# Optimization experiments

Measured on AMD Instinct MI355X. Metric: run time of the kernel, lower is better.

The kernel has to match this reference:

```python
import jax, jax.numpy as jnp
from jax import lax
import numpy as np

D_MODEL = 1024
BATCH = 4
SEQ = 8192
DEPTH = 1
DEC_BATCH = 8
DEC_SEQ = 32
PAST_LEN = 4096

CHUNK = 64
N_META = 16
Q_BLOCK = 128
META_PAD = Q_BLOCK - N_META
RET_HEADS = 4
RET_QK_DIM = D_MODEL // 8
RET_V_DIM = D_MODEL // 4
RET_QK_W = RET_HEADS * RET_QK_DIM
RET_V_W = RET_HEADS * RET_V_DIM
FOX_HEADS = 8
FOX_DIM = D_MODEL // 8
FOX_W = FOX_HEADS * FOX_DIM
D_FF = 4 * D_MODEL
ROPE_BASE = 10000.0
EPS = 1e-6
NEG_INF = -1e30
IN_SIZES = (RET_QK_W, RET_QK_W, RET_V_W, RET_V_W, FOX_W, FOX_W, FOX_W, FOX_HEADS, D_MODEL, D_MODEL)
IN_W = 2 * RET_QK_W + 2 * RET_V_W + 3 * FOX_W + FOX_HEADS + 2 * D_MODEL


def rmsnorm(x, g):
    xf = x.astype(jnp.float32)
    y = xf * lax.rsqrt(jnp.mean(xf * xf, axis=-1, keepdims=True) + EPS)
    return (y * g.astype(jnp.float32)).astype(x.dtype)


def rotary(x, pos):
    half = x.shape[-1] // 2
    inv = ROPE_BASE ** (-jnp.arange(half, dtype=jnp.float32) / half)
    ang = pos.astype(jnp.float32)[:, None] * inv[None, :]
    cos = jnp.cos(ang)[:, None, :]
    sin = jnp.sin(ang)[:, None, :]
    xf = x.astype(jnp.float32)
    x1, x2 = xf[..., :half], xf[..., half:]
    return jnp.concatenate([x1 * cos - x2 * sin, x2 * cos + x1 * sin], axis=-1).astype(x.dtype)


def retention_log_decay():
    return jnp.log(1.0 - 2.0 ** (-5.0 - jnp.arange(RET_HEADS, dtype=jnp.float32)))


def retention_block(q, k, v, state, log_gamma):
    c_len = q.shape[2]
    n = jnp.arange(c_len, dtype=jnp.float32)
    lg = log_gamma[:, None]
    diff = n[:, None] - n[None, :]
    decay = jnp.where(diff >= 0, jnp.exp(lg[..., None] * jnp.maximum(diff, 0.0)), 0.0)
    qf, kf, vf = q.astype(jnp.float32), k.astype(jnp.float32), v.astype(jnp.float32)
    scores = jnp.einsum('bhnd,bhmd->bhnm', qf, kf) * decay
    inner = jnp.einsum('bhnm,bhmv->bhnv', scores, vf)
    cross = jnp.einsum('bhnd,bhdv->bhnv', qf * jnp.exp(lg * (n + 1.0))[..., None], state)
    new_state = jnp.exp(lg * c_len)[..., None] * state + jnp.einsum(
        'bhmd,bhmv->bhdv', kf * jnp.exp(lg * (c_len - 1.0 - n))[..., None], vf)
    return inner + cross, new_state


def retention_out(y, rg, gn_g):
    y = jnp.swapaxes(y, 1, 2)
    b, t = y.shape[0], y.shape[1]
    yc = y - jnp.mean(y, axis=-1, keepdims=True)
    yn = yc * lax.rsqrt(jnp.mean(yc * yc, axis=-1, keepdims=True) + EPS)
    yn = yn.reshape(b, t, RET_V_W) * gn_g.astype(jnp.float32)
    return (jax.nn.silu(rg.astype(jnp.float32)) * yn).astype(rg.dtype)


def fox_attend(q, k, v, cq, ck, allowed):
    s = jnp.einsum('bhqd,bhkd->bhqk', q.astype(jnp.float32), k.astype(jnp.float32)) * (FOX_DIM ** -0.5)
    s = s + cq[..., :, None] - ck[..., None, :]
    s = jnp.where(allowed, s, NEG_INF)
    p = jax.nn.softmax(s, axis=-1)
    return jnp.einsum('bhqk,bhkd->bhqd', p, v.astype(jnp.float32))


def project_in(h, pos, norm1_g, w_in, b_forget, q_norm_g, k_norm_g):
    b, t, _ = h.shape
    xn = rmsnorm(h, norm1_g)
    z = jnp.einsum('btd,de->bte', xn, w_in)
    cuts = [int(c) for c in np.cumsum(IN_SIZES)[:-1]]
    rq, rk, rv, rg, fq, fk, fv, ff, ga, gb = jnp.split(z, cuts, axis=-1)
    rq = rotary(rq.reshape(b, t, RET_HEADS, RET_QK_DIM), pos)
    rk = rotary(rk.reshape(b, t, RET_HEADS, RET_QK_DIM), pos) * (RET_QK_DIM ** -0.5)
    rv = rv.reshape(b, t, RET_HEADS, RET_V_DIM)
    fq = rmsnorm(fq.reshape(b, t, FOX_HEADS, FOX_DIM), q_norm_g)
    fk = rmsnorm(fk.reshape(b, t, FOX_HEADS, FOX_DIM), k_norm_g)
    fv = fv.reshape(b, t, FOX_HEADS, FOX_DIM)
    logf = jax.nn.log_sigmoid(ff.astype(jnp.float32) + b_forget.astype(jnp.float32))
    return rq, rk, rv, rg, fq, fk, fv, logf, ga, gb


def merge_and_mlp(h, ret_o, fox_o, ga, gb, w_ret_out, w_fox_out, w_o, norm2_g, w_ff1, w_ff2):
    m = jax.nn.sigmoid(ga) * (ret_o @ w_ret_out) + jax.nn.sigmoid(gb) * (fox_o @ w_fox_out)
    h = h + m @ w_o
    u = jax.nn.relu(rmsnorm(h, norm2_g) @ w_ff1)
    return h + (u * u) @ w_ff2


def prompt_layer(h, pos, valid, lw):
    (norm1_g, w_in, b_forget, q_norm_g, k_norm_g, ret_gn_g,
     w_ret_out, w_fox_out, w_o, norm2_g, w_ff1, w_ff2) = lw
    b, l_len, _ = h.shape
    rq, rk, rv, rg, fq, fk, fv, logf, ga, gb = project_in(h, pos, norm1_g, w_in, b_forget, q_norm_g, k_norm_g)
    rk = rk * valid[None, :, None, None].astype(rk.dtype)
    n_chunks = l_len // CHUNK
    log_gamma = retention_log_decay()

    def to_chunks(a):
        return a.reshape(b, n_chunks, CHUNK, a.shape[2], a.shape[3]).transpose(1, 0, 3, 2, 4)

    def step(state, qkv):
        q_c, k_c, v_c = qkv
        o_c, state = retention_block(q_c, k_c, v_c, state, log_gamma)
        return state, o_c

    s0 = jnp.zeros((b, RET_HEADS, RET_QK_DIM, RET_V_DIM), jnp.float32)
    s_fin, o = lax.scan(step, s0, (to_chunks(rq), to_chunks(rk), to_chunks(rv)))
    o = o.transpose(1, 2, 0, 3, 4).reshape(b, RET_HEADS, l_len, RET_V_DIM)
    ret_o = retention_out(o, rg, ret_gn_g)
    logf = jnp.where(valid[None, :, None], logf, 0.0)
    c = jnp.cumsum(logf, axis=1).transpose(0, 2, 1)
    qh, kh, vh = fq.transpose(0, 2, 1, 3), fk.transpose(0, 2, 1, 3), fv.transpose(0, 2, 1, 3)
    n_blocks = l_len // Q_BLOCK
    qb = qh.reshape(b, FOX_HEADS, n_blocks, Q_BLOCK, FOX_DIM).transpose(2, 0, 1, 3, 4)
    cb = c.reshape(b, FOX_HEADS, n_blocks, Q_BLOCK).transpose(2, 0, 1, 3)
    kpos = jnp.arange(l_len)

    def attend_block(args):
        q_i, c_i, blk = args
        qpos = blk * Q_BLOCK + jnp.arange(Q_BLOCK)
        allowed = (kpos[None, :] <= qpos[:, None]) & valid[None, :]
        return fox_attend(q_i, kh, vh, c_i, c, allowed)

    ob = lax.map(attend_block, (qb, cb, jnp.arange(n_blocks)))
    fox_o = ob.transpose(1, 0, 3, 2, 4).reshape(b, l_len, FOX_W).astype(h.dtype)
    h = merge_and_mlp(h, ret_o, fox_o, ga, gb, w_ret_out, w_fox_out, w_o, norm2_g, w_ff1, w_ff2)
    return h, s_fin, fk[:, META_PAD:], fv[:, META_PAD:], logf[:, META_PAD:]


def sample_layer(h, state, cache_k, cache_v, cache_logf, lw):
    (norm1_g, w_in, b_forget, q_norm_g, k_norm_g, ret_gn_g,
     w_ret_out, w_fox_out, w_o, norm2_g, w_ff1, w_ff2) = lw
    b, t, _ = h.shape
    past = cache_k.shape[1]
    pos = past + jnp.arange(t)
    rq, rk, rv, rg, fq, fk, fv, logf, ga, gb = project_in(h, pos, norm1_g, w_in, b_forget, q_norm_g, k_norm_g)
    o, s_new = retention_block(rq.transpose(0, 2, 1, 3), rk.transpose(0, 2, 1, 3), rv.transpose(0, 2, 1, 3),
                               state.astype(jnp.float32), retention_log_decay())
    ret_o = retention_out(o, rg, ret_gn_g)
    k_all = jnp.concatenate([cache_k.astype(fk.dtype), fk], axis=1).transpose(0, 2, 1, 3)
    v_all = jnp.concatenate([cache_v.astype(fv.dtype), fv], axis=1).transpose(0, 2, 1, 3)
    c = jnp.cumsum(jnp.concatenate([cache_logf.astype(jnp.float32), logf], axis=1), axis=1).transpose(0, 2, 1)
    allowed = jnp.arange(past + t)[None, :] <= (past + jnp.arange(t))[:, None]
    fo = fox_attend(fq.transpose(0, 2, 1, 3), k_all, v_all, c[..., past:], c, allowed)
    fox_o = fo.transpose(0, 2, 1, 3).reshape(b, t, FOX_W).astype(h.dtype)
    h = merge_and_mlp(h, ret_o, fox_o, ga, gb, w_ret_out, w_fox_out, w_o, norm2_g, w_ff1, w_ff2)
    return h, s_new.astype(state.dtype), fk, fv, logf


def setup_inputs(seed: int = 0) -> dict:
    key = jax.random.key(seed)
    ks = jax.random.split(key, 20)
    nrm = jax.random.normal
    x_prompt = nrm(ks[0], (BATCH, SEQ, D_MODEL), jnp.float32)
    x_sample = nrm(ks[1], (DEC_BATCH, DEC_SEQ, D_MODEL), jnp.float32)
    state_ret = 0.3 * nrm(ks[2], (DEPTH, DEC_BATCH, RET_HEADS, RET_QK_DIM, RET_V_DIM), jnp.float32)
    cache_fox_k = nrm(ks[3], (DEPTH, DEC_BATCH, PAST_LEN, FOX_HEADS, FOX_DIM), jnp.float32)
    cache_fox_v = nrm(ks[4], (DEPTH, DEC_BATCH, PAST_LEN, FOX_HEADS, FOX_DIM), jnp.float32)
    b_forget = jnp.linspace(1.0, 5.0, FOX_HEADS, dtype=jnp.float32)[None, :] + 0.1 * nrm(ks[5], (DEPTH, FOX_HEADS), jnp.float32)
    cache_fox_logf = jax.nn.log_sigmoid(
        b_forget[:, None, None, :] + 0.5 * nrm(ks[6], (DEPTH, DEC_BATCH, PAST_LEN, FOX_HEADS), jnp.float32))
    meta_tokens = nrm(ks[7], (N_META, D_MODEL), jnp.float32)
    norm1_g = 1.0 + 0.02 * nrm(ks[8], (DEPTH, D_MODEL), jnp.float32)
    w_in = nrm(ks[9], (DEPTH, D_MODEL, IN_W), jnp.float32) * D_MODEL ** -0.5
    q_norm_g = 1.0 + 0.02 * nrm(ks[10], (DEPTH, FOX_DIM), jnp.float32)
    k_norm_g = 1.0 + 0.02 * nrm(ks[11], (DEPTH, FOX_DIM), jnp.float32)
    ret_gn_g = 1.0 + 0.02 * nrm(ks[12], (DEPTH, RET_V_W), jnp.float32)
    w_ret_out = nrm(ks[13], (DEPTH, RET_V_W, D_MODEL), jnp.float32) * RET_V_W ** -0.5
    w_fox_out = nrm(ks[14], (DEPTH, FOX_W, D_MODEL), jnp.float32) * FOX_W ** -0.5
    w_o = nrm(ks[15], (DEPTH, D_MODEL, D_MODEL), jnp.float32) * D_MODEL ** -0.5
    norm2_g = 1.0 + 0.02 * nrm(ks[16], (DEPTH, D_MODEL), jnp.float32)
    w_ff1 = nrm(ks[17], (DEPTH, D_MODEL, D_FF), jnp.float32) * D_MODEL ** -0.5
    w_ff2 = nrm(ks[18], (DEPTH, D_FF, D_MODEL), jnp.float32) * D_FF ** -0.5
    return {"x_prompt": x_prompt, "x_sample": x_sample, "state_ret": state_ret,
            "cache_fox_k": cache_fox_k, "cache_fox_v": cache_fox_v, "cache_fox_logf": cache_fox_logf,
            "meta_tokens": meta_tokens, "norm1_g": norm1_g, "w_in": w_in, "b_forget": b_forget,
            "q_norm_g": q_norm_g, "k_norm_g": k_norm_g, "ret_gn_g": ret_gn_g,
            "w_ret_out": w_ret_out, "w_fox_out": w_fox_out, "w_o": w_o, "norm2_g": norm2_g,
            "w_ff1": w_ff1, "w_ff2": w_ff2}
# ... rest of the reference not shown
```

## Files before the change

kernel.hip:

```cpp
#include <hip/hip_runtime.h>
#include <hip/hip_cooperative_groups.h>
#include <cstdio>
#include <cstdint>
namespace cg = cooperative_groups;

#ifndef MULTI_LAUNCH
#define MULTI_LAUNCH 0
#endif

typedef short bf16x8 __attribute__((ext_vector_type(8)));
typedef short s16x4 __attribute__((ext_vector_type(4)));
typedef float f32x16 __attribute__((ext_vector_type(16)));
typedef float f32x4 __attribute__((ext_vector_type(4)));
typedef float f32x2 __attribute__((ext_vector_type(2)));
typedef unsigned u32x4 __attribute__((ext_vector_type(4)));
typedef unsigned u32x2 __attribute__((ext_vector_type(2)));
typedef __bf16 bf2_t __attribute__((ext_vector_type(2)));
typedef unsigned short bf16_t;
#define DI __device__ __forceinline__
#define MFMA(a, b, c) __builtin_amdgcn_mfma_f32_32x32x16_bf16((a), (b), (c), 0, 0, 0)

constexpr int D = 1024, LP = 8320, OFF = 128, VAL0 = 112, MPR = 33280, MT = 33536, INW = 8200, DFF = 4096;
constexpr int NTM = MT / 256;
constexpr float EPS = 1e-6f, LOG2E = 1.4426950408889634f;
constexpr float ATT_SC = 0.08838834764831845f * 1.4426950408889634f;
constexpr int LDS_BYTES = 163840;

constexpr size_t SZ_ACT = (size_t)MT * 1024 * 2;
constexpr size_t WS_CTL = 0;
constexpr size_t WS_XN = 4096;
constexpr size_t WS_WIN = WS_XN + SZ_ACT;
constexpr size_t WS_WRET = WS_WIN + (size_t)8192 * 1024 * 2;
constexpr size_t WS_WFOX = WS_WRET + 2097152;
constexpr size_t WS_WO = WS_WFOX + 2097152;
constexpr size_t WS_WFF1 = WS_WO + 2097152;
constexpr size_t WS_WFF2 = WS_WFF1 + 8388608;
constexpr size_t WS_RQ = WS_WFF2 + 8388608;
constexpr size_t WS_RK = WS_RQ + SZ_ACT / 2;
constexpr size_t WS_RV = WS_RK + SZ_ACT / 2;
constexpr size_t WS_RG = WS_RV + SZ_ACT;
constexpr size_t WS_FQ = WS_RG + SZ_ACT;
constexpr size_t WS_FK = WS_FQ + SZ_ACT;
constexpr size_t WS_VT = WS_FK + SZ_ACT;
constexpr size_t WS_LOGF = WS_VT + (size_t)4 * 8 * 128 * LP * 2;
constexpr size_t WS_NCKP = WS_LOGF + (size_t)MT * 8 * 4;
constexpr size_t WS_NCKS = WS_NCKP + (size_t)32 * LP * 4;
constexpr size_t WS_ROPE = WS_NCKS + (size_t)64 * 4128 * 4;
constexpr size_t WS_SSQ = WS_ROPE + (size_t)LP * 64 * 8;
constexpr size_t WS_GAS = WS_SSQ + (size_t)MT * 8 * 4;
constexpr size_t WS_GBS = WS_GAS + 524288;
constexpr size_t WS_SSQS = WS_GBS + 524288;
constexpr size_t WS_END = WS_SSQS + 32768;
constexpr size_t WS_TG = WS_XN;
constexpr size_t WS_M = WS_RV;
constexpr size_t WS_A2 = WS_FK;
constexpr size_t WS_U = WS_RQ;
static_assert(WS_END <= (size_t)512 * 1024 * 1024, "workspace too large");
static_assert(WS_U + (size_t)MT * 4096 * 2 == WS_FK, "U alias");

constexpr size_t O_Y = 0, O_YS = 33554432, O_PST = O_YS + 262144, O_PK = O_PST + 524288, O_PV = O_PK + 33619968, O_PLF = O_PV + 33619968,
                 O_SST = O_PLF + 262656, O_SK = O_SST + 1048576, O_SV = O_SK + 262144, O_SLF = O_SV + 262144;

struct Params {
    const float* x_prompt; const float* x_sample; const float* state_ret; const float* cache_k; const float* cache_v; const float* cache_logf;
    const float* meta; const float* norm1_g; const float* w_in; const float* b_forget; const float* q_norm_g; const float* k_norm_g; const float* ret_gn_g;
    const float* w_ret_out; const float* w_fox_out; const float* w_o; const float* norm2_g; const float* w_ff1; const float* w_ff2;
    float* out; unsigned char* ws; int ph_lo, ph_hi, coop, pad;
};

DI unsigned pk2(float a, float b) { f32x2 v = {a, b}; bf2_t r = __builtin_convertvector(v, bf2_t); return __builtin_bit_cast(unsigned, r); }
DI bf16_t f2bf(float a) { return (bf16_t)(pk2(a, 0.f) & 0xffffu); }
DI float bflo(unsigned u) { return __uint_as_float(u << 16); }
DI float bfhi(unsigned u) { return __uint_as_float(u & 0xffff0000u); }
DI float bf2f(bf16_t u) { return __uint_as_float(((unsigned)u) << 16); }
DI int crow(int i, int h) { return (i & 3) + 8 * (i >> 2) + 4 * h; }
DI float ex2(float x) { return __builtin_amdgcn_exp2f(x); }
DI float frcp(float x) { return __builtin_amdgcn_rcpf(x); }
DI float frsq(float x) { return __builtin_amdgcn_rsqf(x); }
DI bf16x8 pack8(const f32x16& x, int s) {
    u32x4 p; p.x = pk2(x[8 * s], x[8 * s + 1]); p.y = pk2(x[8 * s + 2], x[8 * s + 3]); p.z = pk2(x[8 * s + 4], x[8 * s + 5]); p.w = pk2(x[8 * s + 6], x[8 * s + 7]);
    return __builtin_bit_cast(bf16x8, p);
}
DI bf16x8 cat4(s16x4 lo, s16x4 hi) { return __builtin_shufflevector(lo, hi, 0, 1, 2, 3, 4, 5, 6, 7); }
DI float wave_sum(float v) {
#pragma unroll
    for (int o = 1; o < 64; o <<= 1) v += __shfl_xor(v, o);
    return v;
}
DI float half_sum32(float v) {
#pragma unroll
    for (int o = 1; o < 32; o <<= 1) v += __shfl_xor(v, o);
    return v;
}
DI void decode_row(int r, int& samp, int& b, int& p) {
    if (r < MPR) { samp = 0; b = r / LP; p = r - b * LP; } else { samp = 1; const int s = r - MPR; b = s >> 5; p = s & 31; }
}
DI int opaque_tid() { int t = threadIdx.x; asm volatile("" : "+v"(t)); return t; }
DI f32x16 zero16() { f32x16 z; for (int i = 0; i < 16; ++i) z[i] = 0.f; return z; }

DI void p0_rows(const Params& P, unsigned char* lds) {
    float* wffT = (float*)lds;
    const int t = opaque_tid();
#pragma unroll
    for (int i = 0; i < 16; ++i) { const int idx = t + 512 * i; const int c = idx >> 3, h = idx & 7; wffT[h * 1024 + c] = P.w_in[(size_t)c * INW + 6144 + h]; }
    __syncthreads();
    const int lane = t & 63, wave = t >> 6;
    bf16_t* XN = (bf16_t*)(P.ws + WS_XN); float* LOGF = (float*)(P.ws + WS_LOGF);
    for (int r = blockIdx.x * 8 + wave; r < MT; r += gridDim.x * 8) {
        int samp, b, p; decode_row(r, samp, b, p);
        const float* src = nullptr;
        if (samp) src = P.x_sample + (size_t)(r - MPR) * D;
        else if (p >= OFF) src = P.x_prompt + ((size_t)b * 8192 + (p - OFF)) * D;
        else if (p >= VAL0) src = P.meta + (size_t)(p - VAL0) * D;
        f32x4 v[4]; float ss = 0.f;
#pragma unroll
        for (int j = 0; j < 4; ++j) {
            if (src) v[j] = *(const f32x4*)(src + 4 * lane + 256 * j); else v[j] = (f32x4){0.f, 0.f, 0.f, 0.f};
            ss += v[j].x * v[j].x + v[j].y * v[j].y + v[j].z * v[j].z + v[j].w * v[j].w;
        }
        ss = wave_sum(ss);
        const float rstd = frsq(ss * (1.f / 1024.f) + EPS);
        float dot[8];
#pragma unroll
        for (int h = 0; h < 8; ++h) dot[h] = 0.f;
#pragma unroll
        for (int j = 0; j < 4; ++j) {
            const f32x4 g = *(const f32x4*)(P.norm1_g + 4 * lane + 256 * j);
            v[j] = v[j] * rstd * g;
            u32x2 o; o.x = pk2(v[j].x, v[j].y); o.y = pk2(v[j].z, v[j].w);
            *(u32x2*)(XN + (size_t)r * D + 4 * lane + 256 * j) = o;
#pragma unroll
            for (int h = 0; h < 8; ++h) { const f32x4 w = *(const f32x4*)(wffT + h * 1024 + 4 * lane + 256 * j); dot[h] += v[j].x * w.x + v[j].y * w.y + v[j].z * w.z + v[j].w * w.w; }
        }
#pragma unroll
        for (int h = 0; h < 8; ++h) dot[h] = wave_sum(dot[h]);
        float mine = dot[0];
#pragma unroll
        for (int h = 1; h < 8; ++h) mine = (lane == h) ? dot[h] : mine;
        if (lane < 8) {
            const float vv = mine + P.b_forget[lane];
            float lf = fminf(vv, 0.f) - log1pf(__expf(-fabsf(vv)));
            if (!samp && p < VAL0) lf = 0.f;
            LOGF[(size_t)r * 8 + lane] = lf;
            if (samp) P.out[O_SLF + (size_t)(r - MPR) * 8 + lane] = lf;
            else if (p >= VAL0) P.out[O_PLF + ((size_t)b * 8208 + (p - VAL0)) * 8 + lane] = lf;
        }
    }
    __syncthreads();
}

DI void transpose_item(const float* W, int ldw, int col0, int K, bf16_t* WT, int n0, int k0, float* tile) {
    const int t = opaque_tid(); const int nn = t & 63, kb = t >> 6;
#pragma unroll
    for (int i = 0; i < 8; ++i) { const int kk = kb + 8 * i; tile[kk * 65 + nn] = W[(size_t)(k0 + kk) * ldw + col0 + nn]; }
    __syncthreads();
    const int n = t >> 3, kc = t & 7;
    float f[8];
#pragma unroll
    for (int e = 0; e < 8; ++e) f[e] = tile[(8 * kc + e) * 65 + n];
    u32x4 o; o.x = pk2(f[0], f[1]); o.y = pk2(f[2], f[3]); o.z = pk2(f[4], f[5]); o.w = pk2(f[6], f[7]);
    *(u32x4*)(WT + (size_t)(n0 + n) * K + k0 + 8 * kc) = o;
    __syncthreads();
}

DI void p0_weights(const Params& P, unsigned char* lds) {
    float* tile = (float*)lds;
    constexpr int I0 = 16 * 128, I1 = 256, I4 = 16 * 64, I5 = 64 * 16;
    constexpr int NIT = I0 + 3 * I1 + I4 + I5;
    for (int it = blockIdx.x; it < NIT; it += gridDim.x) {
        int r = it;
        if (r < I0) { const int kt = r / 128, nt = r % 128; const int n0 = nt * 64; transpose_item(P.w_in, INW, n0 + (n0 >= 6144 ? 8 : 0), 1024, (bf16_t*)(P.ws + WS_WIN), n0, kt * 64, tile); continue; } r -= I0;
        if (r < I1) { transpose_item(P.w_ret_out, 1024, (r % 16) * 64, 1024, (bf16_t*)(P.ws + WS_WRET), (r % 16) * 64, (r / 16) * 64, tile); continue; } r -= I1;
        if (r < I1) { transpose_item(P.w_fox_out, 1024, (r % 16) * 64, 1024, (bf16_t*)(P.ws + WS_WFOX), (r % 16) * 64, (r / 16) * 64, tile); continue; } r -= I1;
        if (r < I1) { transpose_item(P.w_o, 1024, (r % 16) * 64, 1024, (bf16_t*)(P.ws + WS_WO), (r % 16) * 64, (r / 16) * 64, tile); continue; } r -= I1;
        if (r < I4) { transpose_item(P.w_ff1, 4096, (r % 64) * 64, 1024, (bf16_t*)(P.ws + WS_WFF1), (r % 64) * 64, (r / 64) * 64, tile); continue; } r -= I4;
        transpose_item(P.w_ff2, 1024, (r % 16) * 64, 4096, (bf16_t*)(P.ws + WS_WFF2), (r % 16) * 64, (r / 16) * 64, tile);
    }
}

DI void p0_misc(const Params& P) {
    f32x2* ROPE = (f32x2*)(P.ws + WS_ROPE);
    for (int idx = blockIdx.x * 512 + threadIdx.x; idx < LP * 64; idx += gridDim.x * 512) {
        const int pp = idx >> 6, c = idx & 63;
        const float pos = (float)(pp - 128);
        const float inv = exp2f(-(float)c * (13.287712379549449f / 64.f));
        const float ang = pos * inv;
        double td = (double)ang * 0.15915494309189535; td -= __builtin_rint(td);
        const float tf = (float)td;
        f32x2 cs; cs.x = __builtin_amdgcn_cosf(tf); cs.y = __builtin_amdgcn_sinf(tf);
        ROPE[idx] = cs;
    }
}

#define AS_GLOBAL __attribute__((address_space(1)))
#define AS_LDS __attribute__((address_space(3)))
DI void dma16(const void* g, unsigned char* l) { __builtin_amdgcn_global_load_lds((const AS_GLOBAL unsigned*)g, (AS_LDS unsigned*)l, 16, 0, 0); }
template <int NBW>
DI void gemm_mainloop(f32x16 (&acc)[2][NBW], const bf16_t* A, size_t lda, int m0, const bf16_t* Bt, size_t ldb, int n0, int K, unsigned char* lds, bool pre = false, bool only_issue = false) {
    constexpr int STAGE = 65536, BOFF = 32768;
    const int t = opaque_tid(), w = t >> 6, lane = t & 63, r = lane & 31, hh = lane >> 5, wm = w >> 1, wn = w & 1;
    const int drow = w * 8 + (lane >> 3);
    const int lchunk = (lane & 7) ^ ((drow >> 1) & 7);
    const bf16_t* ap = A + (size_t)(m0 + drow) * lda + lchunk * 8;
    const bf16_t* bp = Bt + (size_t)n0 * ldb + lchunk * 8;
    size_t bro[NBW];
#pragma unroll
    for (int j = 0; j < NBW; ++j) {
        const int rho = 64 * j + drow; const int wnh = rho / (32 * NBW), wi = rho % (32 * NBW);
        bro[j] = (size_t)(wnh * 32 * NBW + NBW * (wi & 31) + (wi >> 5)) * ldb;
    }
    unsigned char* ldst = lds + w * 1024 + lane * 16;
#define GEMM_ISSUE(KT, ST) do { const int k1_ = (KT) << 6; unsigned char* d_ = ldst + (ST) * STAGE; \
        _Pragma("unroll") for (int j_ = 0; j_ < 4; ++j_) dma16(ap + (size_t)(64 * j_) * lda + k1_, d_ + j_ * 8192); \
        _Pragma("unroll") for (int j_ = 0; j_ < NBW; ++j_) dma16(bp + bro[j_] + k1_, d_ + BOFF + j_ * 8192); } while (0)
    if (!pre) GEMM_ISSUE(0, 0);
    if (only_issue) return;
    __syncthreads();
    const int nk = K >> 6;
    const int xr = (r >> 1) & 7;
    int xo[4];
#pragma unroll
    for (int s = 0; s < 4; ++s) xo[s] = ((2 * s + hh) ^ xr) << 4;
    const int aofs = (wm * 64 + r) * 128;
    const int bofs = BOFF + (wn * 32 * NBW + r) * 128;
#pragma unroll 1
    for (int kt = 0; kt < nk; ++kt) {
        const unsigned char* st = lds + (kt & 1) * STAGE;
#pragma unroll
        for (int s = 0; s < 4; ++s) {
            if (s == 1 && kt + 1 < nk) GEMM_ISSUE(kt + 1, (kt + 1) & 1);
            bf16x8 a[2], b[NBW];
#pragma unroll
            for (int mb = 0; mb < 2; ++mb) a[mb] = *(const bf16x8*)(st + aofs + mb * 4096 + xo[s]);
#pragma unroll
            for (int nb = 0; nb < NBW; ++nb) b[nb] = *(const bf16x8*)(st + bofs + nb * 4096 + xo[s]);
#pragma unroll
            for (int mb = 0; mb < 2; ++mb)
#pragma unroll
                for (int nb = 0; nb < NBW; ++nb) acc[mb][nb] = MFMA(a[mb], b[nb], acc[mb][nb]);
        }
        __syncthreads();
    }
#undef GEMM_ISSUE
}

DI void epi_p1(const Params& P, f32x16 (&acc)[2][4], int m0, int n0) {
    const int t = opaque_tid(), w = t >> 6, lane = t & 63, r = lane & 31, hh = lane >> 5, wm = w >> 1, wn = w & 1;
    const int seg = (n0 + wn * 128) >> 7;
    unsigned char* ws = P.ws; float* out = P.out;
    const int rbase = m0 + wm * 64 + 4 * hh;
    const int c4 = 4 * r;
    if (seg < 8) {
        const bool isk = seg >= 4; const int head = seg & 3;
        bf16_t* dst = (bf16_t*)(ws + (isk ? WS_RK : WS_RQ)); const float scl = isk ? 0.08838834764831845f : 1.f;
        const float* rope = (const float*)(ws + WS_ROPE);
        const float sgn = (r < 16) ? -1.f : 1.f; const int f4 = 4 * (r & 15);
#pragma unroll
        for (int mb = 0; mb < 2; ++mb)
#pragma unroll
            for (int g = 0; g < 4; ++g) {
                const int rowb = rbase + mb * 32 + 8 * g; int samp, b, p0; decode_row(rowb, samp, b, p0);
                const int ridx0 = samp ? 4224 + p0 : p0;
#pragma unroll
                for (int e = 0; e < 4; ++e) {
                    const int i = 4 * g + e; const size_t row = rowb + e;
                    const f32x4 cs0 = *(const f32x4*)(rope + ((size_t)(ridx0 + e) * 64 + f4) * 2), cs1 = *(const f32x4*)(rope + ((size_t)(ridx0 + e) * 64 + f4) * 2 + 4);
                    const float cc[4] = {cs0.x, cs0.z, cs1.x, cs1.z}, sn[4] = {cs0.y, cs0.w, cs1.y, cs1.w};
                    float o[4];
#pragma unroll
                    for (int nb = 0; nb < 4; ++nb) { const float v = acc[mb][nb][i]; const float pv = __shfl_xor(v, 16); o[nb] = (v * cc[nb] + sgn * pv * sn[nb]) * scl; }
                    u32x2 ov; ov.x = pk2(o[0], o[1]); ov.y = pk2(o[2], o[3]);
                    __builtin_nontemporal_store(ov, (u32x2*)(dst + row * 512 + head * 128 + c4));
                }
            }
    } else if (seg < 24) {
        bf16_t* dst = (bf16_t*)(ws + (seg < 16 ? WS_RV : WS_RG)); const int cb = (seg & 7) * 128 + c4;
#pragma unroll
        for (int mb = 0; mb < 2; ++mb)
#pragma unroll
            for (int i = 0; i < 16; ++i) {
                const size_t row = rbase + mb * 32 + (i & 3) + 8 * (i >> 2);
                u32x2 ov; ov.x = pk2(acc[mb][0][i], acc[mb][1][i]); ov.y = pk2(acc[mb][2][i], acc[mb][3][i]);
                __builtin_nontemporal_store(ov, (u32x2*)(dst + row * 1024 + cb));
            }
    } else if (seg < 40) {
        const bool isk = seg >= 32; const int head = seg & 7;
        const f32x4 gv = *(const f32x4*)((isk ? P.k_norm_g : P.q_norm_g) + c4);
        bf16_t* dst = (bf16_t*)(ws + (isk ? WS_FK : WS_FQ));
#pragma unroll
        for (int mb = 0; mb < 2; ++mb)
#pragma unroll
            for (int g = 0; g < 4; ++g) {
                const int rowb = rbase + mb * 32 + 8 * g; int samp, b, p0; decode_row(rowb, samp, b, p0);
#pragma unroll
                for (int e = 0; e < 4; ++e) {
                    const int i = 4 * g + e; const size_t row = rowb + e; const int p = p0 + e;
                    float ss = 0.f;
#pragma unroll
                    for (int nb = 0; nb < 4; ++nb) ss += acc[mb][nb][i] * acc[mb][nb][i];
                    ss = half_sum32(ss);
                    const float rstd = frsq(ss * (1.f / 128.f) + EPS);
                    f32x4 y; y.x = acc[mb][0][i] * rstd * gv.x; y.y = acc[mb][1][i] * rstd * gv.y; y.z = acc[mb][2][i] * rstd * gv.z; y.w = acc[mb][3][i] * rstd * gv.w;
                    u32x2 ov; ov.x = pk2(y.x, y.y); ov.y = pk2(y.z, y.w);
                    __builtin_nontemporal_store(ov, (u32x2*)(dst + row * 1024 + head * 128 + c4));
                    if (isk) {
                        if (samp) __builtin_nontemporal_store(y, (f32x4*)(out + O_SK + ((size_t)(b * 32 + p) * 8 + head) * 128 + c4));
                        else if (p >= VAL0) __builtin_nontemporal_store(y, (f32x4*)(out + O_PK + (((size_t)b * 8208 + (p - VAL0)) * 8 + head) * 128 + c4));
                    }
                }
            }
    } else if (seg < 48) {
        const int head = seg & 7; bf16_t* VT = (bf16_t*)(ws + WS_VT);
#pragma unroll
        for (int mb = 0; mb < 2; ++mb)
#pragma unroll
            for (int g = 0; g < 4; ++g) {
                const int rowb = rbase + mb * 32 + 8 * g; int samp, b, p0; decode_row(rowb, samp, b, p0);
#pragma unroll
                for (int e = 0; e < 4; ++e) {
                    const int i = 4 * g + e; const int p = p0 + e;
                    f32x4 y; y.x = acc[mb][0][i]; y.y = acc[mb][1][i]; y.z = acc[mb][2][i]; y.w = acc[mb][3][i];
                    if (samp) __builtin_nontemporal_store(y, (f32x4*)(out + O_SV + ((size_t)(b * 32 + p) * 8 + head) * 128 + c4));
                    else if (p >= VAL0) __builtin_nontemporal_store(y, (f32x4*)(out + O_PV + (((size_t)b * 8208 + (p - VAL0)) * 8 + head) * 128 + c4));
                }
                if (!samp) {
#pragma unroll
                    for (int nb = 0; nb < 4; ++nb) {
                        u32x2 o; o.x = pk2(acc[mb][nb][4 * g], acc[mb][nb][4 * g + 1]); o.y = pk2(acc[mb][nb][4 * g + 2], acc[mb][nb][4 * g + 3]);
                        *(u32x2*)(VT + ((size_t)((b * 8 + head) * 128 + c4 + nb)) * LP + p0) = o;
                    }
                }
            }
    } else {
        const bool isb = seg >= 56; const int cb = (seg & 7) * 128 + c4;
        bf16_t* dp = (bf16_t*)out + (isb ? (size_t)33554432 : 0);
        bf16_t* dsm = (bf16_t*)(ws + (isb ? WS_GBS : WS_GAS));
#pragma unroll
        for (int mb = 0; mb < 2; ++mb)
#pragma unroll
            for (int g = 0; g < 4; ++g) {
                const int rowb = rbase + mb * 32 + 8 * g; int samp, b, p0; decode_row(rowb, samp, b, p0);
#pragma unroll
                for (int e = 0; e < 4; ++e) {
                    const int i = 4 * g + e; const int p = p0 + e;
                    bf16_t* d = nullptr;
                    if (samp) d = dsm + (size_t)(b * 32 + p) * 1024; else if (p >= OFF) d = dp + ((size_t)b * 8192 + (p - OFF)) * 1024;
                    if (d) {
                        float s[4];
#pragma unroll
                        for (int nb = 0; nb < 4; ++nb) s[nb] = frcp(1.f + ex2(-LOG2E * acc[mb][nb][i]));
                        u32x2 ov; ov.x = pk2(s[0], s[1]); ov.y = pk2(s[2], s[3]);
                        __builtin_nontemporal_store(ov, (u32x2*)(d + cb));
                    }
                }
            }
// ... 500 lines not shown
            for (int j = 0; j < 26; ++j) { const int p = 130 * lane + 26 * bt + j; run += (double)v[j]; nck[p] = (p < VAL0) ? -1e30f : -(float)run; }
        }
    } else {
        const int s = seq - 32, sb = s >> 3, h = s & 7;
        const float* cl = P.cache_logf + (size_t)sb * 4096 * 8 + h;
        float* nck = (float*)(P.ws + WS_NCKS) + (size_t)s * 4128;
        double loc = 0.0;
#pragma unroll 1
        for (int bt = 0; bt < 4; ++bt) {
            float v[16];
#pragma unroll
            for (int j = 0; j < 16; ++j) v[j] = cl[(size_t)(64 * lane + 16 * bt + j) * 8];
#pragma unroll
            for (int j = 0; j < 16; ++j) loc += (double)v[j];
        }
        const double inc = wave_incl_scan(loc, lane);
        double run = inc - loc;
#pragma unroll 1
        for (int bt = 0; bt < 4; ++bt) {
            float v[16];
#pragma unroll
            for (int j = 0; j < 16; ++j) v[j] = cl[(size_t)(64 * lane + 16 * bt + j) * 8];
#pragma unroll
            for (int j = 0; j < 16; ++j) { const int p = 64 * lane + 16 * bt + j; run += (double)v[j]; nck[p] = -(float)run; }
        }
        const double tot = __shfl(inc, 63);
        const float* lf = (const float*)(P.ws + WS_LOGF) + ((size_t)MPR + sb * 32) * 8 + h;
        const double mine = (lane < 32) ? (double)lf[(size_t)lane * 8] : 0.0;
        const double inc2 = wave_incl_scan(mine, lane);
        if (lane < 32) nck[4096 + lane] = -(float)(tot + inc2);
    }
}

DI void phase_p2(const Params& P, unsigned char* lds) {
    constexpr int NRET = 192, NCUM = 12;
    for (int it = blockIdx.x; it < NRET + NCUM; it += gridDim.x) {
        if (it < NRET) { ret_passA_item(P, lds, it); __syncthreads(); }
        else { const int seq = (it - NRET) * 8 + (threadIdx.x >> 6); cumsum_seq(P, seq, threadIdx.x & 63); }
    }
}

DI void attn_prompt_item(const Params& P, unsigned char* lds, int b, int head, int qb, float qkb2) {
    const int t = opaque_tid(), w = t >> 6, lane = t & 63, r = lane & 31, hh = lane >> 5;
    const bf16_t* FK = (const bf16_t*)(P.ws + WS_FK); const bf16_t* VT = (const bf16_t*)(P.ws + WS_VT); bf16_t* FQ = (bf16_t*)(P.ws + WS_FQ);
    const float* NCK = (const float*)(P.ws + WS_NCKP) + (size_t)(b * 8 + head) * LP;
    const int q0 = OFF + 256 * qb, qw0 = q0 + 32 * w, myq = qw0 + r;
    const float cref = -NCK[q0];
    bf16_t* qp = FQ + ((size_t)b * LP + myq) * 1024 + head * 128;
    bf16x8 qf[8];
#pragma unroll
    for (int s = 0; s < 8; ++s) qf[s] = *(const bf16x8*)(qp + 16 * s + 8 * hh);
    f32x16 o[4];
#pragma unroll
    for (int db = 0; db < 4; ++db) o[db] = zero16();
    float m_run = -1e30f, l_run = 0.f;
    const int kt_last = (q0 + 255) >> 6;
    constexpr int BUF = 36864, VOFF = 17408, BOFF = 35840, WMOFF = 3 * BUF;
    const int kkey = t >> 4, kdc = t & 15;
    const int vd = t >> 3, vkc = t & 7;
    const bf16_t* kg = FK + ((size_t)b * LP + kkey) * 1024 + head * 128 + kdc * 8;
    const bf16_t* vg = VT + ((size_t)((b * 8 + head) * 128 + vd)) * LP + vkc * 8;
    u32x4 kr[2], vr[2]; float br = 0.f;
#define ATT_GLOAD(KT) do { const int kbase_ = (KT) * 64; \
        kr[0] = *(const u32x4*)(kg + (size_t)kbase_ * 1024); kr[1] = *(const u32x4*)(kg + (size_t)(kbase_ + 32) * 1024); \
        vr[0] = *(const u32x4*)(vg + kbase_); vr[1] = *(const u32x4*)(vg + (size_t)64 * LP + kbase_); \
        if (t < 64) br = (NCK[kbase_ + t] + cref) * LOG2E; } while (0)
#define ATT_SWRITE(BI) do { unsigned char* sb_ = lds + (BI) * BUF; \
        *(u32x4*)(sb_ + kkey * 272 + kdc * 16) = kr[0]; *(u32x4*)(sb_ + (kkey + 32) * 272 + kdc * 16) = kr[1]; \
        *(u32x4*)(sb_ + VOFF + vd * 144 + vkc * 16) = vr[0]; *(u32x4*)(sb_ + VOFF + (vd + 64) * 144 + vkc * 16) = vr[1]; \
        if (t < 64) *(float*)(sb_ + BOFF + t * 4) = br; } while (0)
#define ATT_PV(SBV, PP) do { _Pragma("unroll") for (int kb_ = 0; kb_ < 2; ++kb_) _Pragma("unroll") for (int sp_ = 0; sp_ < 2; ++sp_) _Pragma("unroll") for (int db_ = 0; db_ < 4; ++db_) { \
        const unsigned char* va_ = (SBV) + VOFF + (32 * db_ + r) * 144 + (32 * kb_ + 16 * sp_ + 4 * hh) * 2; \
        o[db_] = MFMA(cat4(*(const s16x4*)va_, *(const s16x4*)(va_ + 16)), PP[kb_][sp_], o[db_]); } } while (0)
    float* WM = (float*)(lds + WMOFF);
    if (t < 16) WM[t] = -1e30f;
    ATT_GLOAD(kt_last); ATT_SWRITE(kt_last % 3);
    __syncthreads();
    const bool late = __builtin_amdgcn_readfirstlane(w) >= 4;
    bf16x8 pp[2][2]; bool pending = false; int pbuf = 0;
#pragma unroll 1
    for (int kt = kt_last; kt >= 1; --kt) {
        const int bi = kt % 3;
        const unsigned char* sb = lds + bi * BUF;
        {
            const f32x4 w0 = *(const f32x4*)(WM + ((kt + 1) & 1) * 8), w1 = *(const f32x4*)(WM + ((kt + 1) & 1) * 8 + 4);
            const float mfloor = fminf(fminf(fminf(w0.x, w0.y), fminf(w0.z, w0.w)), fminf(fminf(w1.x, w1.y), fminf(w1.z, w1.w)));
            const float blast = *(const float*)(sb + BOFF + 63 * 4);
            if (blast + qkb2 < mfloor - 32.f) break;
        }
        const bool more = kt > 1;
        if (more) ATT_GLOAD(kt - 1);
        if (pending) { ATT_PV(lds + pbuf * BUF, pp); pending = false; }
        float wmin = -1e30f;
        if (kt * 64 <= qw0 + 31) {
            f32x16 st[2];
#pragma unroll
            for (int kb = 0; kb < 2; ++kb) {
                st[kb] = zero16();
#pragma unroll
                for (int s = 0; s < 8; ++s) {
                    const bf16x8 a = *(const bf16x8*)(sb + (32 * kb + r) * 272 + (16 * s + 8 * hh) * 2);
                    st[kb] = MFMA(a, qf[s], st[kb]);
                }
            }
            const bool need_mask = (kt * 64 + 63 > qw0);
            float mx = -1e30f;
#pragma unroll
            for (int kb = 0; kb < 2; ++kb)
#pragma unroll
                for (int g = 0; g < 4; ++g) {
                    const f32x4 bz = *(const f32x4*)(sb + BOFF + (32 * kb + 8 * g + 4 * hh) * 4);
#pragma unroll
                    for (int e = 0; e < 4; ++e) {
                        float v = st[kb][4 * g + e] * ATT_SC + bz[e];
                        if (need_mask) { const int key = kt * 64 + 32 * kb + 8 * g + 4 * hh + e; v = (key > myq) ? -1e30f : v; }
                        st[kb][4 * g + e] = v; mx = fmaxf(mx, v);
                    }
                }
            mx = fmaxf(mx, __shfl_xor(mx, 32));
            const float m_new = fmaxf(m_run, mx);
            const bool grew = __builtin_amdgcn_ballot_w64(m_new > m_run) != 0ull;
            float ps = 0.f;
#pragma unroll
            for (int kb = 0; kb < 2; ++kb)
#pragma unroll
                for (int i = 0; i < 16; ++i) { const float pv = ex2(st[kb][i] - m_new); st[kb][i] = pv; ps += pv; }
            if (grew) {
                const float alpha = ex2(m_run - m_new); m_run = m_new;
                l_run = l_run * alpha;
#pragma unroll
                for (int db = 0; db < 4; ++db) o[db] = o[db] * alpha;
            }
            l_run += ps;
#pragma unroll
            for (int kb = 0; kb < 2; ++kb)
#pragma unroll
                for (int sp = 0; sp < 2; ++sp) pp[kb][sp] = pack8(st[kb], sp);
            if (late) { pending = true; pbuf = bi; }
            else ATT_PV(sb, pp);
            wmin = m_run;
#pragma unroll
            for (int of = 1; of < 32; of <<= 1) wmin = fminf(wmin, __shfl_xor(wmin, of));
        }
        if (lane == 0) WM[(kt & 1) * 8 + w] = wmin;
        if (more) ATT_SWRITE((kt - 1) % 3);
        __syncthreads();
    }
    if (pending) ATT_PV(lds + pbuf * BUF, pp);
#undef ATT_GLOAD
#undef ATT_SWRITE
#undef ATT_PV
    const float lt = l_run + __shfl_xor(l_run, 32);
    const float inv = frcp(lt);
#pragma unroll
    for (int db = 0; db < 4; ++db)
#pragma unroll
        for (int g = 0; g < 4; ++g) {
            u32x2 ov; ov.x = pk2(o[db][4 * g] * inv, o[db][4 * g + 1] * inv); ov.y = pk2(o[db][4 * g + 2] * inv, o[db][4 * g + 3] * inv);
            *(u32x2*)(qp + 32 * db + 8 * g + 4 * hh) = ov;
        }
}

DI void attn_sample_item(const Params& P, unsigned char* lds, int sb, int head) {
    const int t = opaque_tid(), w = t >> 6, lane = t & 63, r = lane & 31, hh = lane >> 5;
    bf16_t* FQ = (bf16_t*)(P.ws + WS_FQ);
    const float* NCK = (const float*)(P.ws + WS_NCKS) + (size_t)(sb * 8 + head) * 4128;
    const float cref = -NCK[4096];
    bf16_t* qrow = FQ + ((size_t)MPR + sb * 32) * 1024 + head * 128;
    bf16x8 qf[8];
#pragma unroll
    for (int s = 0; s < 8; ++s) qf[s] = *(const bf16x8*)(qrow + (size_t)r * 1024 + 16 * s + 8 * hh);
    f32x16 o[4];
#pragma unroll
    for (int db = 0; db < 4; ++db) o[db] = zero16();
    float m_run = -1e30f, l_run = 0.f;
#pragma unroll 1
    for (int tile = w; tile < 129; tile += 8) {
        const float *kbase, *vbase;
        if (tile < 128) { const size_t off = ((size_t)sb * 4096 + 32 * tile) * 1024 + head * 128; kbase = P.cache_k + off; vbase = P.cache_v + off; }
        else { const size_t off = (size_t)sb * 32 * 1024 + head * 128; kbase = P.out + O_SK + off; vbase = P.out + O_SV + off; }
        f32x16 st = zero16();
#pragma unroll
        for (int s = 0; s < 8; ++s) {
            const float* kp = kbase + (size_t)r * 1024 + 16 * s + 8 * hh;
            const f32x4 k0 = *(const f32x4*)kp, k1 = *(const f32x4*)(kp + 4);
            u32x4 pk; pk.x = pk2(k0.x, k0.y); pk.y = pk2(k0.z, k0.w); pk.z = pk2(k1.x, k1.y); pk.w = pk2(k1.z, k1.w);
            st = MFMA(__builtin_bit_cast(bf16x8, pk), qf[s], st);
        }
        float mx = -1e30f;
#pragma unroll
        for (int g = 0; g < 4; ++g) {
            const f32x4 bz = *(const f32x4*)(NCK + 32 * tile + 8 * g + 4 * hh);
#pragma unroll
            for (int e = 0; e < 4; ++e) {
                float v = st[4 * g + e] * ATT_SC + (bz[e] + cref) * LOG2E;
                if (tile == 128) { const int key = 8 * g + 4 * hh + e; v = (key > r) ? -1e30f : v; }
                st[4 * g + e] = v; mx = fmaxf(mx, v);
            }
        }
        mx = fmaxf(mx, __shfl_xor(mx, 32));
        const float m_new = fmaxf(m_run, mx);
        const float alpha = ex2(m_run - m_new); m_run = m_new;
        float ps = 0.f;
#pragma unroll
        for (int i = 0; i < 16; ++i) { const float pv = ex2(st[i] - m_new); st[i] = pv; ps += pv; }
        l_run = l_run * alpha + ps;
#pragma unroll
        for (int db = 0; db < 4; ++db) o[db] = o[db] * alpha;
#pragma unroll
        for (int sp = 0; sp < 2; ++sp) {
            const bf16x8 pb = pack8(st, sp);
#pragma unroll
            for (int db = 0; db < 4; ++db) {
                const float* vp = vbase + (size_t)(16 * sp + 4 * hh) * 1024 + 32 * db + r;
                float f[8];
#pragma unroll
                for (int j = 0; j < 8; ++j) f[j] = vp[(size_t)((j & 3) + 8 * (j >> 2)) * 1024];
                u32x4 pk; pk.x = pk2(f[0], f[1]); pk.y = pk2(f[2], f[3]); pk.z = pk2(f[4], f[5]); pk.w = pk2(f[6], f[7]);
                o[db] = MFMA(__builtin_bit_cast(bf16x8, pk), pb, o[db]);
            }
        }
    }
    const float lt = l_run + __shfl_xor(l_run, 32);
    float* Ol = (float*)lds; float* ML = (float*)(lds + 131072);
#pragma unroll
    for (int db = 0; db < 4; ++db)
#pragma unroll
        for (int i = 0; i < 16; ++i) Ol[(w * 128 + 32 * db + crow(i, hh)) * 32 + r] = o[db][i];
    if (hh == 0) { ML[(w * 32 + r) * 2] = m_run; ML[(w * 32 + r) * 2 + 1] = lt; }
    __syncthreads();
    {
        const int q = t & 31, dg = t >> 5;
        float M = -1e30f;
#pragma unroll
        for (int ww = 0; ww < 8; ++ww) M = fmaxf(M, ML[(ww * 32 + q) * 2]);
        float L = 0.f, a[8];
#pragma unroll
        for (int e = 0; e < 8; ++e) a[e] = 0.f;
#pragma unroll
        for (int ww = 0; ww < 8; ++ww) {
            const float f = ex2(ML[(ww * 32 + q) * 2] - M); L += ML[(ww * 32 + q) * 2 + 1] * f;
#pragma unroll
            for (int e = 0; e < 8; ++e) a[e] += Ol[(ww * 128 + dg * 8 + e) * 32 + q] * f;
        }
        const float inv = frcp(L);
        u32x4 ov; ov.x = pk2(a[0] * inv, a[1] * inv); ov.y = pk2(a[2] * inv, a[3] * inv); ov.z = pk2(a[4] * inv, a[5] * inv); ov.w = pk2(a[6] * inv, a[7] * inv);
        *(u32x4*)(qrow + (size_t)q * 1024 + dg * 8) = ov;
    }
    __syncthreads();
}

DI void phase_p3(const Params& P, unsigned char* lds) {
    constexpr int N_RETP = 208, N_RETS = 32, N_AS = 64, N_AP = 1024;
    constexpr int NITEMS = N_RETP + N_RETS + N_AS + N_AP;
    int* s_item = (int*)(lds + LDS_BYTES - 16);
    unsigned* ctr = (unsigned*)(P.ws + WS_CTL);
    float qkb2;
    {
        const int lane = threadIdx.x & 63;
        float gq = fmaxf(fabsf(P.q_norm_g[lane]), fabsf(P.q_norm_g[lane + 64])), gk = fmaxf(fabsf(P.k_norm_g[lane]), fabsf(P.k_norm_g[lane + 64]));
#pragma unroll
        for (int o = 1; o < 64; o <<= 1) { gq = fmaxf(gq, __shfl_xor(gq, o)); gk = fmaxf(gk, __shfl_xor(gk, o)); }
        qkb2 = 128.f * gq * gk * 1.02f * ATT_SC;
    }
    for (;;) {
        if (threadIdx.x == 0) *s_item = (int)atomicAdd(ctr, 1u);
        __syncthreads();
        int it = *s_item;
        __syncthreads();
        if (it >= NITEMS) break;
        if (it < 256) { const int head = 7 - (it >> 7), rem = it & 127; attn_prompt_item(P, lds, rem & 3, head, 31 - (rem >> 2), qkb2); continue; } it -= 256;
        if (it < N_RETP) { ret_passC_prompt(P, lds, it / 13, it % 13); continue; } it -= N_RETP;
        if (it < N_RETS) { ret_sample_item(P, lds, it >> 2, it & 3); continue; } it -= N_RETS;
        if (it < N_AS) { attn_sample_item(P, lds, it >> 3, it & 7); continue; } it -= N_AS;
        { const int head = 5 - (it >> 7), rem = it & 127; attn_prompt_item(P, lds, rem & 3, head, 31 - (rem >> 2), qkb2); }
    }
}

DI void light_grid_barrier(unsigned* ctl, unsigned seam) {
    asm volatile("s_waitcnt vmcnt(0)" ::: "memory");
    __syncthreads();
    if (threadIdx.x == 0) {
        const unsigned g = blockIdx.x & 7u, gs = (gridDim.x - g + 7u) >> 3, ng = gridDim.x < 8u ? gridDim.x : 8u;
        __builtin_amdgcn_fence(__ATOMIC_RELEASE, "agent");
        asm volatile("s_waitcnt vmcnt(0)" ::: "memory");
        const unsigned old = __hip_atomic_fetch_add(ctl + 64 + 32 * g, 1u, __ATOMIC_RELAXED, __HIP_MEMORY_SCOPE_AGENT);
        if (old == seam * gs + gs - 1u) {
            __builtin_amdgcn_fence(__ATOMIC_ACQ_REL, "agent");
            asm volatile("s_waitcnt vmcnt(0)" ::: "memory");
            const unsigned oldt = __hip_atomic_fetch_add(ctl + 32, 1u, __ATOMIC_RELAXED, __HIP_MEMORY_SCOPE_AGENT);
            if (oldt == seam * ng + ng - 1u) {
                __builtin_amdgcn_fence(__ATOMIC_ACQ_REL, "agent");
                asm volatile("s_waitcnt vmcnt(0)" ::: "memory");
                for (unsigned j = 0; j < ng; ++j) __hip_atomic_store(ctl + 320 + 32 * j, seam + 1u, __ATOMIC_RELAXED, __HIP_MEMORY_SCOPE_AGENT);
            }
        }
        while (__hip_atomic_load(ctl + 320 + 32 * g, __ATOMIC_RELAXED, __HIP_MEMORY_SCOPE_AGENT) < seam + 1u) __builtin_amdgcn_s_sleep(8);
        __builtin_amdgcn_fence(__ATOMIC_ACQUIRE, "agent");
        asm volatile("s_waitcnt vmcnt(0)" ::: "memory");
    }
    __syncthreads();
}

__global__ void __launch_bounds__(512) mega_fwd(Params P) {
    extern __shared__ __attribute__((aligned(16))) unsigned char lds[];
    cg::grid_group grid = cg::this_grid();
#define RUN_PHASE(K, BODY) do { if (P.ph_lo <= (K) && (K) < P.ph_hi) { BODY; if (P.coop && (K) + 1 < P.ph_hi) { if (P.pad) grid.sync();     light_grid_barrier((unsigned*)(P.ws + WS_CTL), (unsigned)(K)); } } } while (0)
    RUN_PHASE(0, (p0_rows(P, lds), p0_weights(P, lds), p0_misc(P)));
    RUN_PHASE(1, phase_p1(P, lds));
    RUN_PHASE(2, phase_p2(P, lds));
    RUN_PHASE(3, phase_p3(P, lds));
    RUN_PHASE(4, phase_p4(P, lds));
    RUN_PHASE(5, phase_p5(P, lds));
    RUN_PHASE(6, phase_p6(P, lds));
    RUN_PHASE(7, phase_p7(P, lds));
#undef RUN_PHASE
}

extern "C" void kernel_launch(void* const* d_in, const int* in_sizes, int n_in, void* d_out, int out_size, void* d_ws, size_t ws_size, hipStream_t stream) {
    static int grid_blocks = 0;
    if (!grid_blocks) {
        int dev = 0, cus = 0, per_cu = 0;
        (void)hipGetDevice(&dev);
        (void)hipDeviceGetAttribute(&cus, hipDeviceAttributeMultiprocessorCount, dev);
        (void)hipFuncSetAttribute((const void*)mega_fwd, hipFuncAttributeMaxDynamicSharedMemorySize, LDS_BYTES);
        (void)hipOccupancyMaxActiveBlocksPerMultiprocessor(&per_cu, (const void*)mega_fwd, 512, LDS_BYTES);
        if (per_cu < 1) { fprintf(stderr, "kernel_launch: occupancy query returned %d\n", per_cu); per_cu = 1; }
        grid_blocks = cus * per_cu;
        if (ws_size < WS_END) fprintf(stderr, "kernel_launch: workspace too small: %zu < %zu\n", ws_size, (size_t)WS_END);
        (void)hipGetLastError();
    }
    Params p{};
    p.x_prompt = (const float*)d_in[0]; p.x_sample = (const float*)d_in[1]; p.state_ret = (const float*)d_in[2]; p.cache_k = (const float*)d_in[3];
    p.cache_v = (const float*)d_in[4]; p.cache_logf = (const float*)d_in[5]; p.meta = (const float*)d_in[6]; p.norm1_g = (const float*)d_in[7];
    p.w_in = (const float*)d_in[8]; p.b_forget = (const float*)d_in[9]; p.q_norm_g = (const float*)d_in[10]; p.k_norm_g = (const float*)d_in[11];
    p.ret_gn_g = (const float*)d_in[12]; p.w_ret_out = (const float*)d_in[13]; p.w_fox_out = (const float*)d_in[14]; p.w_o = (const float*)d_in[15];
    p.norm2_g = (const float*)d_in[16]; p.w_ff1 = (const float*)d_in[17]; p.w_ff2 = (const float*)d_in[18];
    p.out = (float*)d_out; p.ws = (unsigned char*)d_ws; p.pad = 0;
    (void)hipMemsetAsync((unsigned char*)d_ws + WS_CTL, 0, 4096, stream);
#if MULTI_LAUNCH
    for (int ph = 0; ph < 8; ++ph) {
        p.ph_lo = ph; p.ph_hi = ph + 1; p.coop = 0;
        hipLaunchKernelGGL(mega_fwd, dim3(grid_blocks), dim3(512), LDS_BYTES, stream, p);
    }
#else
    p.ph_lo = 0; p.ph_hi = 8; p.coop = 1;
    void* args[] = {&p};
    hipError_t e = hipLaunchCooperativeKernel((void*)mega_fwd, dim3(grid_blocks), dim3(512), args, LDS_BYTES, stream);
    if (e != hipSuccess) fprintf(stderr, "cooperative launch failed: %s (grid %d)\n", hipGetErrorString(e), grid_blocks);
#endif
}
```

Baseline: 2.310 ms.

## Replace grid barrier with hierarchical per-XCD barrier in megakernel

Replaces the existing light grid barrier between phases with a two-level barrier. Blocks first arrive on a counter for their own XCD, read from the hardware XCC_ID register, and the last arriver of each XCD then arrives on a top-level counter. The aim is to cut cross-die atomic contention and spin traffic at each of the seven phase barriers. It adds a registration pass that counts blocks per XCD, a spin timeout fallback that breaks out of the wait, and an extra workspace region that must be cleared with a memset before each launch.

```diff
diff --git a/kernel.hip b/kernel.hip
--- a/kernel.hip
+++ b/kernel.hip
@@ -50,7 +50,8 @@
 constexpr size_t WS_GAS = WS_SSQ + (size_t)MT * 8 * 4;
 constexpr size_t WS_GBS = WS_GAS + 524288;
 constexpr size_t WS_SSQS = WS_GBS + 524288;
-constexpr size_t WS_END = WS_SSQS + 32768;
+constexpr size_t WS_BAR = WS_SSQS + 32768;
+constexpr size_t WS_END = WS_BAR + 16384;
 constexpr size_t WS_TG = WS_XN;
 constexpr size_t WS_M = WS_RV;
 constexpr size_t WS_A2 = WS_FK;
@@ -1157,10 +1158,74 @@
     __syncthreads();
 }
 
+#define XB_TMO      128
+#define XB_XCNT(j)  (256  + 64 * (j))
+#define XB_XSUB(j)  (1280 + 64 * (j))
+#define XB_XGEN(j)  (2304 + 64 * (j))
+#define XB_TOP      3328
+#define XB_TOPGEN   3392
+#define XB_SPIN_CAP (1u << 18)
+DI unsigned xb_ld(unsigned* p)              { return __hip_atomic_load(p, __ATOMIC_RELAXED, __HIP_MEMORY_SCOPE_AGENT); }
+DI unsigned xb_add(unsigned* p, unsigned v) { return __hip_atomic_fetch_add(p, v, __ATOMIC_RELAXED, __HIP_MEMORY_SCOPE_AGENT); }
+DI unsigned xb_xcc_id() { return (unsigned)__builtin_amdgcn_s_getreg((3 << 11) | 20) & 0xFu; }
+#define XB_SPIN(cond, bar) do { unsigned _sp = 0; while (cond) { __builtin_amdgcn_s_sleep(1); \
+    if ((++_sp & 255u) == 0u) { if (xb_ld(&(bar)[XB_TMO])) break; if (_sp > XB_SPIN_CAP) { atomicAdd(&(bar)[XB_TMO], 1u); break; } } } } while (0)
+struct XcdBarrier { unsigned* bar; unsigned x; volatile AS_LDS unsigned* st; };
+DI XcdBarrier xcd_barrier_post(unsigned* bar, volatile AS_LDS unsigned* st) {
+    XcdBarrier b; b.bar = bar; b.x = xb_xcc_id(); b.st = st;
+    if (threadIdx.x == 0) (void)xb_add(&bar[XB_XCNT(b.x)], 1u);
+    return b;
+}
+DI void xcd_barrier_complete(unsigned* bar, unsigned x, unsigned& nloc, unsigned& nx) {
+    const unsigned G = gridDim.x * gridDim.y * gridDim.z;
+    unsigned sum, cnt, mine, sp = 0u;
+    for (;;) {
+        sum = 0u; cnt = 0u; mine = 0u;
+#pragma unroll
+        for (unsigned j = 0; j < 16; ++j) { const unsigned c = xb_ld(&bar[XB_XCNT(j)]); sum += c; cnt += (c > 0u) ? 1u : 0u; mine = (j == x) ? c : mine; }
+        if (sum == G) break;
+        __builtin_amdgcn_s_sleep(1);
+        if ((++sp & 255u) == 0u) { if (xb_ld(&bar[XB_TMO])) break; if (sp > XB_SPIN_CAP) { atomicAdd(&bar[XB_TMO], 1u); break; } }
+    }
+    nloc = mine > 0u ? mine : 1u; nx = cnt > 0u ? cnt : 1u;
+}
+DI void xcd_barrier(const XcdBarrier& b) {
+    asm volatile("s_waitcnt vmcnt(0)" ::: "memory");
+    __syncthreads();
+    if (threadIdx.x == 0) {
+        unsigned* bar = b.bar;
+        __builtin_amdgcn_s_waitcnt(0);
+        unsigned nloc = b.st[0], nx = b.st[1];
+        if (nloc == 0u) { xcd_barrier_complete(bar, b.x, nloc, nx); b.st[0] = nloc; b.st[1] = nx; }
+        const unsigned old = xb_add(&bar[XB_XSUB(b.x)], 1u);
+        const unsigned gen = old / nloc;
+        if (old + 1u == (gen + 1u) * nloc) {
+            __builtin_amdgcn_fence(__ATOMIC_RELEASE, "agent");
+            asm volatile("s_waitcnt vmcnt(0)" ::: "memory");
+            const unsigned og = xb_add(&bar[XB_TOP], 1u);
+            const unsigned tg = og / nx;
+            if (og + 1u == (tg + 1u) * nx) xb_add(&bar[XB_TOPGEN], 1u);
+            else XB_SPIN(xb_ld(&bar[XB_TOPGEN]) == tg, bar);
+            __builtin_amdgcn_fence(__ATOMIC_ACQUIRE, "agent");
+            xb_add(&bar[XB_XGEN(b.x)], 1u);
+            asm volatile("s_waitcnt vmcnt(0)" ::: "memory");
+        } else {
+            XB_SPIN(xb_ld(&bar[XB_XGEN(b.x)]) == gen, bar);
+            __builtin_amdgcn_fence(__ATOMIC_ACQUIRE, "agent");
+            asm volatile("s_waitcnt vmcnt(0)" ::: "memory");
+        }
+    }
+    __syncthreads();
+}
+
 __global__ void __launch_bounds__(512) mega_fwd(Params P) {
     extern __shared__ __attribute__((aligned(16))) unsigned char lds[];
     cg::grid_group grid = cg::this_grid();
-#define RUN_PHASE(K, BODY) do { if (P.ph_lo <= (K) && (K) < P.ph_hi) { BODY; if (P.coop && (K) + 1 < P.ph_hi) { if (P.pad) grid.sync();     light_grid_barrier((unsigned*)(P.ws + WS_CTL), (unsigned)(K)); } } } while (0)
+    volatile AS_LDS unsigned* xst = (volatile AS_LDS unsigned*)(lds + LDS_BYTES - 32);
+    if (threadIdx.x < 2) xst[threadIdx.x] = 0u;
+    __syncthreads();
+    const XcdBarrier xb = xcd_barrier_post((unsigned*)(P.ws + WS_BAR), xst);
+#define RUN_PHASE(K, BODY) do { if (P.ph_lo <= (K) && (K) < P.ph_hi) { BODY; if (P.coop && (K) + 1 < P.ph_hi) { if (P.pad) grid.sync();     xcd_barrier(xb); } } } while (0)
     RUN_PHASE(0, (p0_rows(P, lds), p0_weights(P, lds), p0_misc(P)));
     RUN_PHASE(1, phase_p1(P, lds));
     RUN_PHASE(2, phase_p2(P, lds));
@@ -1192,6 +1257,7 @@
     p.ret_gn_g = (const float*)d_in[12]; p.w_ret_out = (const float*)d_in[13]; p.w_fox_out = (const float*)d_in[14]; p.w_o = (const float*)d_in[15];
     p.norm2_g = (const float*)d_in[16]; p.w_ff1 = (const float*)d_in[17]; p.w_ff2 = (const float*)d_in[18];
     p.out = (float*)d_out; p.ws = (unsigned char*)d_ws; p.pad = 0;
+    (void)hipMemsetAsync((unsigned char*)d_ws + WS_BAR, 0, 16384, stream);
     (void)hipMemsetAsync((unsigned char*)d_ws + WS_CTL, 0, 4096, stream);
 #if MULTI_LAUNCH
     for (int ph = 0; ph < 8; ++ph) {
```

New measurement: 2.289 ms. Within noise of the previous version (-0.9%).
